# Optimization experiments

Measured on AMD Instinct MI355X. Metric: run time of the kernel, lower is better.

Reference implementation:

```python
"""One layer of a hybrid bidirectional encoder trunk applied to two request groups that share the same weights.

Inputs:  x_prompt (BATCH, SEQ, D_MODEL), x_sample (DEC_BATCH, DEC_SEQ, D_MODEL),
         p_prompt (DEPTH, BATCH, SEQ, 256), p_sample (DEPTH, DEC_BATCH, DEC_SEQ, 256), weights.
Outputs: (y_prompt (BATCH, SEQ, D_MODEL), y_sample (DEC_BATCH, DEC_SEQ, D_MODEL)).

Layer: h = RMSNorm(x); z = h @ W_in (single combined projection, columns split between
the RWKV-7 branch, the 2-D neighbourhood-attention branch and the two merge gates);
branch outputs are projected to D_MODEL, merged by per-channel sigmoid gates, passed
through one output projection and added to x; then RMSNorm + SwiGLU FFN residual; then
the gated per-layer input embedding is added. A final RMSNorm closes the trunk.
"""
import jax, jax.numpy as jnp
from jax import lax
import numpy as np

D_MODEL = 1024
BATCH = 1
SEQ = 16384
DEPTH = 1
DEC_BATCH = 16
DEC_SEQ = 2048

HEAD_DIM = 64
RWKV_WIDTH = D_MODEL // 2
RWKV_HEADS = RWKV_WIDTH // HEAD_DIM
NA_WIDTH = D_MODEL // 2
NA_HEADS = NA_WIDTH // HEAD_DIM
DECAY_LORA = 64
AAA_LORA = 64
GATE_LORA = 128
GRID_W = 64
NA_ROWS = 8
NA_COLS = 16
D_FF = -(-8 * D_MODEL // (3 * 256)) * 256
PLE_DIM = 256
NORM_EPS = 1e-6
GN_EPS = 64e-5
RWKV_SIZES = (RWKV_WIDTH, RWKV_WIDTH, RWKV_WIDTH, DECAY_LORA, DECAY_LORA, AAA_LORA, AAA_LORA, GATE_LORA)
RWKV_SPLITS = tuple(int(s) for s in np.cumsum(RWKV_SIZES)[:-1])
RWKV_IN = sum(RWKV_SIZES)
NA_IN = 3 * NA_WIDTH
GATE_IN = 2 * D_MODEL
D_IN = RWKV_IN + NA_IN + GATE_IN


def rmsnorm(x, g):
    xf = x.astype(jnp.float32)
    y = xf * lax.rsqrt(jnp.mean(xf * xf, axis=-1, keepdims=True) + NORM_EPS)
    return (y * g.astype(jnp.float32)).astype(x.dtype)


def centred_shift(z, mu_prev, mu_next):
    zp = jnp.pad(z[:, :-1], ((0, 0), (1, 0), (0, 0)))
    zn = jnp.pad(z[:, 1:], ((0, 0), (0, 1), (0, 0)))
    return z + mu_prev * (zp - z) + mu_next * (zn - z)


def wkv7_scan(r, w, k, v, a, b, reverse):
    """Directional RWKV-7 recurrence. Inputs (B, T, H, N) float32; returns (B, T, H, N).
    State S (B, H, N_v, N_k): S <- S diag(w) + (S a) b^T + v k^T ; y = S r.
    Forward reads the state including token t, backward reads it before adding t."""
    B, T, H, N = r.shape
    xs = tuple(jnp.moveaxis(t, 1, 0) for t in (r, w, k, v, a, b))

    def step(S, inp):
        r_t, w_t, k_t, v_t, a_t, b_t = inp
        S_new = (S * w_t[:, :, None, :]
                 + jnp.einsum('bhvk,bhk->bhv', S, a_t)[..., None] * b_t[:, :, None, :]
                 + v_t[..., None] * k_t[:, :, None, :])
        y = jnp.einsum('bhvk,bhk->bhv', S if reverse else S_new, r_t)
        return S_new, y

    S0 = jnp.zeros((B, H, N, N), jnp.float32)
    _, ys = lax.scan(step, S0, xs, reverse=reverse)
    return jnp.moveaxis(ys, 0, 1)


def rwkv7_branch(z, L):
    """z: (B, T, RWKV_IN) projected columns -> (B, T, RWKV_WIDTH)."""
    B, T, _ = z.shape
    f32 = jnp.float32
    z = centred_shift(z, L['mu_prev'], L['mu_next'])
    r, k, v, wd_f, wd_b, ad_f, ad_b, gd = jnp.split(z, RWKV_SPLITS, axis=-1)
    r, k, v = r.astype(f32), k.astype(f32), v.astype(f32)

    def decay(wd, w0, w2):
        w = -jax.nn.softplus(-(w0.astype(f32) + (jnp.tanh(wd) @ w2).astype(f32))) - 0.5
        return jnp.exp(-jnp.exp(w))

    def rate(ad, a0, a2):
        return jax.nn.sigmoid(a0.astype(f32) + (ad @ a2).astype(f32))

    w_f = decay(wd_f, L['w0_f'], L['w2_f'])
    w_b = decay(wd_b, L['w0_b'], L['w2_b'])
    a_f = rate(ad_f, L['a0_f'], L['a2_f'])
    a_b = rate(ad_b, L['a0_b'], L['a2_b'])
    g = (jax.nn.sigmoid(gd) @ L['g2']).astype(f32)
    k_a = L['k_a'].astype(f32)
    k_f = k * (1.0 + (a_f - 1.0) * k_a)
    k_b = k * (1.0 + (a_b - 1.0) * k_a)

    hd = lambda t: t.reshape(B, T, RWKV_HEADS, HEAD_DIM)
    kk = hd(k * L['k_k'].astype(f32))
    kk = kk / jnp.maximum(jnp.sqrt(jnp.sum(kk * kk, axis=-1, keepdims=True)), 1e-12)
    rh, vh = hd(r), hd(v)
    o = (wkv7_scan(rh, hd(w_f), hd(k_f), vh, -kk, kk * hd(a_f), False)
         + wkv7_scan(rh, hd(w_b), hd(k_b), vh, -kk, kk * hd(a_b), True))
    mu = jnp.mean(o, axis=-1, keepdims=True)
    var = jnp.mean(jnp.square(o - mu), axis=-1, keepdims=True)
    o = (o - mu) * lax.rsqrt(var + GN_EPS)
    o = o.reshape(B, T, RWKV_WIDTH) * L['lnx_w'].astype(f32) + L['lnx_b'].astype(f32)
    bonus = jnp.sum(rh * hd(0.5 * (k_f + k_b)) * L['r_k'].astype(f32), axis=-1, keepdims=True) * vh
    o = o + bonus.reshape(B, T, RWKV_WIDTH)
    return (o * g).astype(z.dtype)


def neighbourhood_attention(q, k, v, rpb):
    """q, k, v: (B, T, NA_WIDTH); rpb: (NA_HEADS, 2*NA_ROWS-1, 2*NA_COLS-1).
    Each token at grid (row, col) attends to the kh x NA_COLS window of neighbours,
    clamped inside the grid. Returns (B, T, NA_WIDTH)."""
    B, T, _ = q.shape
    rows = T // GRID_W
    kh = min(NA_ROWS, rows)
    shp = (B, rows, GRID_W, NA_HEADS, HEAD_DIM)
    q, k, v = q.reshape(shp), k.reshape(shp), v.reshape(shp)
    row_start = jnp.clip(jnp.arange(rows) - kh // 2, 0, rows - kh)
    cols = jnp.arange(GRID_W)
    col_idx = (jnp.clip(cols - NA_COLS // 2, 0, GRID_W - NA_COLS)[:, None]
               + jnp.arange(NA_COLS)[None, :])
    dc_idx = col_idx - cols[:, None] + (NA_COLS - 1)
    col_bias = rpb.astype(jnp.float32)[:, :, dc_idx]
    scale = HEAD_DIM ** -0.5

    def row_block(r):
        rs = row_start[r]
        kr = lax.dynamic_slice_in_dim(k, rs, kh, axis=1)[:, :, col_idx]
        vr = lax.dynamic_slice_in_dim(v, rs, kh, axis=1)[:, :, col_idx]
        qr = lax.dynamic_index_in_dim(q, r, axis=1, keepdims=False)
        s = jnp.einsum('bwhd,biwjhd->bhwij', qr, kr).astype(jnp.float32) * scale
        dr = rs + jnp.arange(kh) - r + (NA_ROWS - 1)
        bias = jnp.take(col_bias, dr, axis=1)
        s = s + jnp.transpose(bias, (0, 2, 1, 3))[None]
        p = jax.nn.softmax(s.reshape(B, NA_HEADS, GRID_W, kh * NA_COLS), axis=-1)
        p = p.reshape(s.shape).astype(v.dtype)
        return jnp.einsum('bhwij,biwjhd->bwhd', p, vr)

    out = lax.map(row_block, jnp.arange(rows))
    return jnp.moveaxis(out, 0, 1).reshape(B, T, NA_WIDTH)


def encoder_layer(x, p, L):
    h = rmsnorm(x, L['g_mix'])
    z = h @ L['w_in']
    z_rwkv = z[..., :RWKV_IN]
    z_na = z[..., RWKV_IN:RWKV_IN + NA_IN]
    z_gate = z[..., RWKV_IN + NA_IN:]
    u_a = rwkv7_branch(z_rwkv, L)
    q, k, v = jnp.split(z_na, 3, axis=-1)
    u_n = neighbourhood_attention(q, k, v, L['rpb'])
    gate_a, gate_n = jnp.split(jax.nn.sigmoid(z_gate), 2, axis=-1)
    m = gate_a * (u_a @ L['w_br_a']) + gate_n * (u_n @ L['w_br_n'])
    x = x + m @ L['w_out']
    h = rmsnorm(x, L['g_ffn'])
    x = x + (jax.nn.silu(h @ L['w_gate']) * (h @ L['w_up'])) @ L['w_down']
    x = x + (p @ L['w_ple']) * jax.nn.sigmoid(rmsnorm(x, L['g_ple']) @ L['w_pg'])
    return x


def trunk(x, p, layers, g_final):
    for i in range(DEPTH):
        L = {name: arr[i] for name, arr in layers.items()}
        x = encoder_layer(x, p[i], L)
    return rmsnorm(x, g_final)


def setup_inputs(seed: int = 0) -> dict:
    key = jax.random.key(seed)
    ks = iter(jax.random.split(key, 40))

    def nrm(shape, scale):
        return scale * jax.random.normal(next(ks), shape, jnp.float32)

    def gain(shape):
        return 1.0 + nrm(shape, 0.02)

    def unif(shape, lo, hi):
        return jax.random.uniform(next(ks), shape, jnp.float32, lo, hi)

    return {
        'x_prompt': nrm((BATCH, SEQ, D_MODEL), 1.0),
        'x_sample': nrm((DEC_BATCH, DEC_SEQ, D_MODEL), 1.0),
        'p_prompt': nrm((DEPTH, BATCH, SEQ, PLE_DIM), 1.0),
        'p_sample': nrm((DEPTH, DEC_BATCH, DEC_SEQ, PLE_DIM), 1.0),
        'g_mix': gain((DEPTH, D_MODEL)),
        'w_in': nrm((DEPTH, D_MODEL, D_IN), D_MODEL ** -0.5),
        'mu_prev': unif((DEPTH, RWKV_IN), 0.0, 0.5),
        'mu_next': unif((DEPTH, RWKV_IN), 0.0, 0.5),
        'w0_f': unif((DEPTH, RWKV_WIDTH), -5.0, -1.0),
        'w2_f': nrm((DEPTH, DECAY_LORA, RWKV_WIDTH), 0.3 * DECAY_LORA ** -0.5),
        'w0_b': unif((DEPTH, RWKV_WIDTH), -5.0, -1.0),
        'w2_b': nrm((DEPTH, DECAY_LORA, RWKV_WIDTH), 0.3 * DECAY_LORA ** -0.5),
        'a0_f': nrm((DEPTH, RWKV_WIDTH), 0.1),
        'a2_f': nrm((DEPTH, AAA_LORA, RWKV_WIDTH), 0.5 * AAA_LORA ** -0.5),
        'a0_b': nrm((DEPTH, RWKV_WIDTH), 0.1),
        'a2_b': nrm((DEPTH, AAA_LORA, RWKV_WIDTH), 0.5 * AAA_LORA ** -0.5),
        'g2': nrm((DEPTH, GATE_LORA, RWKV_WIDTH), GATE_LORA ** -0.5),
        'k_k': 0.85 + nrm((DEPTH, RWKV_WIDTH), 0.02),
        'k_a': gain((DEPTH, RWKV_WIDTH)),
        'r_k': nrm((DEPTH, RWKV_HEADS, HEAD_DIM), 0.1),
        'lnx_w': gain((DEPTH, RWKV_WIDTH)),
        'lnx_b': nrm((DEPTH, RWKV_WIDTH), 0.01),
        'rpb': nrm((DEPTH, NA_HEADS, 2 * NA_ROWS - 1, 2 * NA_COLS - 1), 0.1),
        'w_br_a': nrm((DEPTH, RWKV_WIDTH, D_MODEL), RWKV_WIDTH ** -0.5),
        'w_br_n': nrm((DEPTH, NA_WIDTH, D_MODEL), NA_WIDTH ** -0.5),
        'w_out': nrm((DEPTH, D_MODEL, D_MODEL), D_MODEL ** -0.5),
        'g_ffn': gain((DEPTH, D_MODEL)),
        'w_gate': nrm((DEPTH, D_MODEL, D_FF), D_MODEL ** -0.5),
        'w_up': nrm((DEPTH, D_MODEL, D_FF), D_MODEL ** -0.5),
        'w_down': nrm((DEPTH, D_FF, D_MODEL), D_FF ** -0.5),
        'g_ple': gain((DEPTH, D_MODEL)),
        'w_ple': nrm((DEPTH, PLE_DIM, D_MODEL), PLE_DIM ** -0.5),
        'w_pg': nrm((DEPTH, D_MODEL, D_MODEL), D_MODEL ** -0.5),
        'g_final': gain((D_MODEL,)),
    }


def reference(x_prompt, x_sample, p_prompt, p_sample, g_mix, w_in, mu_prev, mu_next,
              w0_f, w2_f, w0_b, w2_b, a0_f, a2_f, a0_b, a2_b, g2, k_k, k_a, r_k,
              lnx_w, lnx_b, rpb, w_br_a, w_br_n, w_out, g_ffn, w_gate, w_up, w_down,
              g_ple, w_ple, w_pg, g_final):
    layers = {
        'g_mix': g_mix, 'w_in': w_in, 'mu_prev': mu_prev, 'mu_next': mu_next,
        'w0_f': w0_f, 'w2_f': w2_f, 'w0_b': w0_b, 'w2_b': w2_b,
        'a0_f': a0_f, 'a2_f': a2_f, 'a0_b': a0_b, 'a2_b': a2_b,
        'g2': g2, 'k_k': k_k, 'k_a': k_a, 'r_k': r_k, 'lnx_w': lnx_w, 'lnx_b': lnx_b,
        'rpb': rpb, 'w_br_a': w_br_a, 'w_br_n': w_br_n, 'w_out': w_out,
        'g_ffn': g_ffn, 'w_gate': w_gate, 'w_up': w_up, 'w_down': w_down,
        'g_ple': g_ple, 'w_ple': w_ple, 'w_pg': w_pg,
    }
    y_prompt = trunk(x_prompt, p_prompt, layers, g_final)
    y_sample = trunk(x_sample, p_sample, layers, g_final)
    return (y_prompt, y_sample)
```

## Files before the change

### kernel.hip

```cpp
#include <hip/hip_runtime.h>
#include <hip/hip_cooperative_groups.h>
#include <cstdio>
#include <cstdint>
namespace cg = cooperative_groups;

#ifndef SKIP_SCAN
#define SKIP_SCAN 0
#endif
#ifndef SKIP_NA
#define SKIP_NA 0
#endif
#ifndef REP_SCAN
#define REP_SCAN 0
#endif
#ifndef REP_MISC
#define REP_MISC 0
#endif
#ifndef REP_NA
#define REP_NA 0
#endif
#ifndef REP_SYNC
#define REP_SYNC 0
#endif
#ifndef KSTAGGER
#define KSTAGGER 1
#endif
#ifndef REP_GEMM
#define REP_GEMM 0
#endif
#ifndef MK_MULTI
#define MK_MULTI 0
#endif

#define DEV __device__ __forceinline__
#define VT ((int)(threadIdx.x & 255))
#define VB ((int)(blockIdx.x * 2 + (threadIdx.x >> 8)))
#define VG ((int)(gridDim.x * 2))

typedef unsigned short bf16_t;
typedef short bf16x8 __attribute__((ext_vector_type(8)));
typedef short bf16x4 __attribute__((ext_vector_type(4)));
typedef float f32x4 __attribute__((ext_vector_type(4)));
typedef float f32x2 __attribute__((ext_vector_type(2)));
typedef unsigned u32x4 __attribute__((ext_vector_type(4)));
typedef unsigned u32x2 __attribute__((ext_vector_type(2)));

constexpr int NT = 49152, NTP = 16384, DM = 1024, ZW = 3456, DFF = 2816;
constexpr int CH = 256, NCHUNK = NT / CH, NSUB = CH / 16;
constexpr int NPH = 13;

constexpr size_t OFF_WIN_T = 4096;
constexpr size_t OFF_WBRA_T = OFF_WIN_T + (size_t)5504 * 1024 * 2;
constexpr size_t OFF_WBRN_T = OFF_WBRA_T + (size_t)1024 * 512 * 2;
constexpr size_t OFF_WOUT_T = OFF_WBRN_T + (size_t)1024 * 512 * 2;
constexpr size_t OFF_WGATE_T = OFF_WOUT_T + (size_t)1024 * 1024 * 2;
constexpr size_t OFF_WUP_T = OFF_WGATE_T + (size_t)2816 * 1024 * 2;
constexpr size_t OFF_WDOWN_T = OFF_WUP_T + (size_t)2816 * 1024 * 2;
constexpr size_t OFF_WPLE_T = OFF_WDOWN_T + (size_t)2816 * 1024 * 2;
constexpr size_t OFF_WPG_T = OFF_WPLE_T + (size_t)1024 * 256 * 2;
constexpr size_t OFF_HMIX = OFF_WPG_T + (size_t)1024 * 1024 * 2;
constexpr size_t OFF_Z = OFF_HMIX + (size_t)NT * 1024 * 2;
constexpr size_t OFF_UA = OFF_Z + (size_t)NT * ZW * 2;
constexpr size_t OFF_LORA = OFF_UA + (size_t)NT * 512 * 2;
constexpr size_t WS_END1 = OFF_LORA + 196608 * 2;
constexpr size_t OFF_X1 = OFF_HMIX;
constexpr size_t OFF_ACT = OFF_X1 + (size_t)NT * 1024 * 4;
constexpr size_t WS_END2 = OFF_ACT + (size_t)NT * DFF * 2;
static_assert(WS_END1 <= 536870912ull && WS_END2 <= 536870912ull, "workspace");
constexpr size_t OUT_PBF = (size_t)NT * 1024 * 2;

constexpr int LDS_BYTES = 131072;

struct Params {
    const float* in[34];
    float* out;
    unsigned char* ws;
    int ph_lo, ph_hi;
};

typedef __bf16 bf16x2n __attribute__((ext_vector_type(2)));
DEV unsigned pk2(float lo, float hi) { const f32x2 v = {lo, hi}; return __builtin_bit_cast(unsigned, __builtin_convertvector(v, bf16x2n)); }
DEV float bf_lo(unsigned u) { return __uint_as_float(u << 16); }
DEV float bf_hi(unsigned u) { return __uint_as_float(u & 0xffff0000u); }
DEV f32x4 ld4bf(const bf16_t* p) { u32x2 u = *(const u32x2*)p; return (f32x4){bf_lo(u.x), bf_hi(u.x), bf_lo(u.y), bf_hi(u.y)}; }
DEV void st4bf(bf16_t* p, f32x4 v) { u32x2 u; u.x = pk2(v[0], v[1]); u.y = pk2(v[2], v[3]); *(u32x2*)p = u; }
DEV float wave_sum(float v) {
#pragma unroll
    for (int o = 32; o > 0; o >>= 1) v += __shfl_xor(v, o);
    return v;
}
DEV float dpp_x1(float v) { return __int_as_float(__builtin_amdgcn_update_dpp(0, __float_as_int(v), 0xB1, 0xF, 0xF, true)); }
DEV float dpp_x2(float v) { return __int_as_float(__builtin_amdgcn_update_dpp(0, __float_as_int(v), 0x4E, 0xF, 0xF, true)); }
DEV float dpp_hm(float v) { return __int_as_float(__builtin_amdgcn_update_dpp(0, __float_as_int(v), 0x141, 0xF, 0xF, true)); }
DEV float dpp_rm(float v) { return __int_as_float(__builtin_amdgcn_update_dpp(0, __float_as_int(v), 0x140, 0xF, 0xF, true)); }
DEV float sum16(float v) { v += dpp_x1(v); v += dpp_x2(v); v += dpp_hm(v); v += dpp_rm(v); return v; }
DEV float sigmoidf_(float x) { return __builtin_amdgcn_rcpf(1.f + __expf(-x)); }
DEV const float* xrow(const Params& p, int t) { return t < NTP ? p.in[0] + (size_t)t * DM : p.in[1] + (size_t)(t - NTP) * DM; }
DEV const float* prow(const Params& p, int t) { return t < NTP ? p.in[2] + (size_t)t * 256 : p.in[3] + (size_t)(t - NTP) * 256; }

template <int rmode = 0>
DEV void transpose_tile(const float* __restrict__ W, int K, int N, bf16_t* __restrict__ Wt, int tile, float* lds) {
    const int ntn = N / 64, kb = tile / ntn, nb = tile % ntn, k0 = kb * 64, n0 = nb * 64, tid = VT;
#pragma unroll
    for (int i = 0; i < 16; ++i) { const int kk = (tid >> 6) + 4 * i; lds[kk * 65 + (tid & 63)] = W[(size_t)(k0 + kk) * N + n0 + (tid & 63)]; }
    __syncthreads();
    const int n = tid >> 2, kq = tid & 3;
    unsigned w[8];
#pragma unroll
    for (int j = 0; j < 8; ++j) w[j] = pk2(lds[(kq * 16 + 2 * j) * 65 + n], lds[(kq * 16 + 2 * j + 1) * 65 + n]);
    const int nsrc = n0 + n, nrow = rmode == 0 ? nsrc : ((nsrc >> 4) * 32 + (nsrc & 15) + (rmode == 2 ? 16 : 0));
    u32x4* dst = (u32x4*)(Wt + (size_t)nrow * K + k0 + kq * 16);
    dst[0] = (u32x4){w[0], w[1], w[2], w[3]};
    dst[1] = (u32x4){w[4], w[5], w[6], w[7]};
    __syncthreads();
}

DEV void norm_row_bf16(const float* __restrict__ src, const float* __restrict__ g, bf16_t* __restrict__ dst, int lane) {
    f32x4 v[4]; float s = 0.f;
#pragma unroll
    for (int j = 0; j < 4; ++j) { v[j] = *(const f32x4*)(src + j * 256 + lane * 4); s += v[j][0] * v[j][0] + v[j][1] * v[j][1] + v[j][2] * v[j][2] + v[j][3] * v[j][3]; }
    s = wave_sum(s);
    const float r = 1.0f / sqrtf(s * (1.f / 1024.f) + 1e-6f);
#pragma unroll
    for (int j = 0; j < 4; ++j) { const f32x4 gg = *(const f32x4*)(g + j * 256 + lane * 4); st4bf(dst + j * 256 + lane * 4, v[j] * r * gg); }
}
DEV void norm_row_f32(const float* __restrict__ src, const float* __restrict__ g, float* __restrict__ dst, int lane) {
    f32x4 v[4]; float s = 0.f;
#pragma unroll
    for (int j = 0; j < 4; ++j) { v[j] = *(const f32x4*)(src + j * 256 + lane * 4); s += v[j][0] * v[j][0] + v[j][1] * v[j][1] + v[j][2] * v[j][2] + v[j][3] * v[j][3]; }
    s = wave_sum(s);
    const float r = 1.0f / sqrtf(s * (1.f / 1024.f) + 1e-6f);
#pragma unroll
    for (int j = 0; j < 4; ++j) { const f32x4 gg = *(const f32x4*)(g + j * 256 + lane * 4); *(f32x4*)(dst + j * 256 + lane * 4) = v[j] * r * gg; }
}

DEV void phase0(const Params& p, unsigned char* ldsb) {
    float* lds = (float*)ldsb;
    constexpr int T0 = 16 * 86, T1 = 8 * 16, T2 = 8 * 16, T3 = 16 * 16, T4 = 16 * 44, T5 = 16 * 44, T6 = 44 * 16, T7 = 4 * 16, T8 = 16 * 16;
    constexpr int NTILES = T0 + T1 + T2 + T3 + T4 + T5 + T6 + T7 + T8 + 48;
    for (int it = VB; it < NTILES; it += VG) {
        int r = it;
        if (r < T0) { transpose_tile(p.in[5], 1024, 5504, (bf16_t*)(p.ws + OFF_WIN_T), r, lds); continue; } r -= T0;
        if (r < T1) { transpose_tile(p.in[23], 512, 1024, (bf16_t*)(p.ws + OFF_WBRA_T), r, lds); continue; } r -= T1;
        if (r < T2) { transpose_tile(p.in[24], 512, 1024, (bf16_t*)(p.ws + OFF_WBRN_T), r, lds); continue; } r -= T2;
        if (r < T3) { transpose_tile(p.in[25], 1024, 1024, (bf16_t*)(p.ws + OFF_WOUT_T), r, lds); continue; } r -= T3;
        if (r < T4) { transpose_tile<1>(p.in[27], 1024, 2816, (bf16_t*)(p.ws + OFF_WGATE_T), r, lds); continue; } r -= T4;
        if (r < T5) { transpose_tile<2>(p.in[28], 1024, 2816, (bf16_t*)(p.ws + OFF_WGATE_T), r, lds); continue; } r -= T5;
        if (r < T6) { transpose_tile(p.in[29], 2816, 1024, (bf16_t*)(p.ws + OFF_WDOWN_T), r, lds); continue; } r -= T6;
        if (r < T7) { transpose_tile(p.in[31], 256, 1024, (bf16_t*)(p.ws + OFF_WPLE_T), r, lds); continue; } r -= T7;
        if (r < T8) { transpose_tile(p.in[32], 1024, 1024, (bf16_t*)(p.ws + OFF_WPG_T), r, lds); continue; } r -= T8;
        bf16_t* lb = (bf16_t*)(p.ws + OFF_LORA);
        if (r < 8) { transpose_tile(p.in[9], 64, 512, lb, r, lds); continue; } r -= 8;
        if (r < 8) { transpose_tile(p.in[11], 64, 512, lb + 32768, r, lds); continue; } r -= 8;
        if (r < 8) { transpose_tile(p.in[13], 64, 512, lb + 65536, r, lds); continue; } r -= 8;
        if (r < 8) { transpose_tile(p.in[15], 64, 512, lb + 98304, r, lds); continue; } r -= 8;
        transpose_tile(p.in[16], 128, 512, lb + 131072, r, lds);
    }
    const int wave = VT >> 6, lane = VT & 63;
    bf16_t* hmix = (bf16_t*)(p.ws + OFF_HMIX);
    for (int t = VB * 4 + wave; t < NT; t += VG * 4) norm_row_bf16(xrow(p, t), p.in[4], hmix + (size_t)t * DM, lane);
}

DEV void gemm_acc(f32x4 (&acc)[4][4], const bf16_t* __restrict__ A, int lda, const bf16_t* __restrict__ Bt, int ldb, int K, unsigned char* lds) {
    const int tid = VT, wid = tid >> 6, lane = tid & 63, wr = wid >> 1, wc = wid & 1, fr = lane & 15, fq = lane >> 4;
    const int lr = tid >> 3, lc = tid & 7;
    const bf16_t* ga = A + (size_t)lr * lda + lc * 8;
    const bf16_t* gb = Bt + (size_t)lr * ldb + lc * 8;
    const size_t sa32 = (size_t)32 * lda, sb32 = (size_t)32 * ldb;
    const int soff = lr * 128 + ((lc ^ (lr & 7)) << 4);
    u32x4 ra[4], rb[4];
    const int nk = K >> 6;
#pragma unroll
    for (int i = 0; i < 4; ++i) { ra[i] = *(const u32x4*)(ga + i * sa32); rb[i] = *(const u32x4*)(gb + i * sb32); }
#pragma unroll
    for (int i = 0; i < 4; ++i) { *(u32x4*)(lds + soff + i * 4096) = ra[i]; *(u32x4*)(lds + 16384 + soff + i * 4096) = rb[i]; }
    __syncthreads();
#pragma unroll 1
    for (int kt = 0; kt < nk; ++kt) {
        const bool more = (kt + 1) < nk;
        if (more) {
#pragma unroll
            for (int i = 0; i < 4; ++i) { ra[i] = *(const u32x4*)(ga + i * sa32 + (kt + 1) * 64); rb[i] = *(const u32x4*)(gb + i * sb32 + (kt + 1) * 64); }
        }
        const unsigned char* sa = lds + (kt & 1) * 32768;
        const unsigned char* sb = sa + 16384;
#pragma unroll
        for (int ks = 0; ks < 2; ++ks) {
            bf16x8 af[4], bfr[4];
            const int ch = ((ks * 4 + fq) ^ (fr & 7)) << 4;
#pragma unroll
            for (int m = 0; m < 4; ++m) af[m] = *(const bf16x8*)(sa + (wr * 64 + m * 16 + fr) * 128 + ch);
#pragma unroll
            for (int n = 0; n < 4; ++n) bfr[n] = *(const bf16x8*)(sb + (wc * 64 + n * 16 + fr) * 128 + ch);
#pragma unroll
            for (int m = 0; m < 4; ++m)
#pragma unroll
                for (int n = 0; n < 4; ++n) acc[m][n] = __builtin_amdgcn_mfma_f32_16x16x32_bf16(bfr[n], af[m], acc[m][n], 0, 0, 0);
        }
        if (more) {
            unsigned char* d = lds + ((kt + 1) & 1) * 32768;
#pragma unroll
            for (int i = 0; i < 4; ++i) { *(u32x4*)(d + soff + i * 4096) = ra[i]; *(u32x4*)(d + 16384 + soff + i * 4096) = rb[i]; }
        }
        __syncthreads();
    }
}
DEV void zero_acc(f32x4 (&acc)[4][4]) {
#pragma unroll
    for (int m = 0; m < 4; ++m)
#pragma unroll
        for (int n = 0; n < 4; ++n) acc[m][n] = (f32x4){0.f, 0.f, 0.f, 0.f};
}

struct TileIter {
    int ntn, per_xcd, i, step, x, rows_x;
    DEV void init(int ntm, int ntn_) {
        ntn = ntn_;
        if ((gridDim.x & 7) == 0 && (ntm & 63) == 0) { x = blockIdx.x & 7; i = (int)(blockIdx.x >> 3) * 2 + (int)(threadIdx.x >> 8); step = (int)(gridDim.x >> 3) * 2; rows_x = ntm >> 3; per_xcd = rows_x * ntn; }
        else { x = -1; i = VB; step = VG; rows_x = ntm; per_xcd = ntm * ntn; }
    }
    DEV bool next(int& tm, int& tn) {
// ... 584 lines not shown
    float sum = 0.f;
#pragma unroll
    for (int i = 0; i < 8; ++i)
#pragma unroll
        for (int kb = 0; kb < 3; ++kb)
#pragma unroll
            for (int j = 0; j < 4; ++j) { const float e = __expf(sc[i][kb][j] - mx); sc[i][kb][j] = e; sum += e; }
    sum += __shfl_xor(sum, 16); sum += __shfl_xor(sum, 32);
    const float inv = 1.f / sum;
    f32x4 oacc[4];
#pragma unroll
    for (int dt = 0; dt < 4; ++dt) oacc[dt] = (f32x4){0.f, 0.f, 0.f, 0.f};
#pragma unroll
    for (int i = 0; i < 8; ++i) {
        unsigned* vts = (unsigned*)(vt + (i & 1) * (64 * 72));
#pragma unroll
        for (int e = 0; e < 4; ++e) {
            const unsigned a = vr[i % 3][0][e], b2 = vr[i % 3][1][e];
            vts[((dg * 8 + 2 * e) * 72 + 2 * kp) >> 1] = (a & 0xffffu) | (b2 << 16);
            vts[((dg * 8 + 2 * e + 1) * 72 + 2 * kp) >> 1] = (a >> 16) | (b2 & 0xffff0000u);
        }
        if (i + 3 < 8) { vr[i % 3][0] = *(const u32x4*)(vbase + (size_t)(i + 3) * 64 * ZW); vr[i % 3][1] = *(const u32x4*)(vbase + (size_t)(i + 3) * 64 * ZW + ZW); }
        __syncthreads();
        const bf16_t* vtr = vt + (i & 1) * (64 * 72);
#pragma unroll
        for (int kb = 0; kb < 3; ++kb) {
            u32x2 pu; pu.x = pk2(sc[i][kb][0], sc[i][kb][1]); pu.y = pk2(sc[i][kb][2], sc[i][kb][3]);
            const bf16x4 pb = __builtin_bit_cast(bf16x4, pu);
#pragma unroll
            for (int dt = 0; dt < 4; ++dt) {
                const bf16x4 a = *(const bf16x4*)(vtr + (dt * 16 + fr) * 72 + (kb0 + kb) * 16 + fq * 4);
                oacc[dt] = __builtin_amdgcn_mfma_f32_16x16x16bf16_1k(a, pb, oacc[dt], 0, 0, 0);
            }
        }
    }
    __syncthreads();
    bf16_t* dstp = to_ua ? (bf16_t*)(p.ws + OFF_UA) + (size_t)qtok * 512 + h * 64 : z + (size_t)qtok * ZW + 1920 + h * 64;
#pragma unroll
    for (int dt = 0; dt < 4; ++dt) st4bf(dstp + dt * 16 + fq * 4, oacc[dt] * inv);
}

DEV void phase2(const Params& p, unsigned char* lds) {
    constexpr int N_L1 = NCHUNK * 16;
    for (int it = VB; it < N_L1; it += VG) {
        if (!SKIP_SCAN) { l1_item(p, it, lds); if (REP_SCAN) { __syncthreads(); l1_item(p, it, lds); } }
        __syncthreads();
    }
}
DEV void phase4(const Params& p, unsigned char* lds) {
    for (int it = VB; it < NCHUNK * 8; it += VG) { l3_item(p, it, lds); __syncthreads(); if (REP_SCAN) { l3_item(p, it, lds); __syncthreads(); } }
}

DEV void tile256_put(unsigned char* lds, int rl, int cl, u32x2 u) { *(u32x2*)(lds + rl * 512 + (((cl >> 3) ^ (rl & 31)) << 4) + ((cl & 7) << 1)) = u; }
DEV void tile256_flush(unsigned char* lds, bf16_t* dst, int ld, int row0, int col0, int oz) {
    __syncthreads();
#pragma unroll
    for (int k = 0; k < 16; ++k) {
        const int idx = (int)threadIdx.x + 512 * k + oz, rl = idx >> 5, ch = idx & 31;
        const u32x4 v = *(const u32x4*)(lds + rl * 512 + ((ch ^ (rl & 31)) << 4));
        *(u32x4*)(dst + (size_t)(row0 + rl) * ld + col0 + ch * 8) = v;
    }
    __syncthreads();
}

template <bool ADD>
DEV void tile256_gate_bf16(unsigned char* lds, const bf16_t* gate, const bf16_t* addend, bf16_t* dst, int ld, const f32x4 (&acc)[8][4], int oz) {
    const int tid = threadIdx.x, wid = tid >> 6, lane = tid & 63, wr = wid >> 2, wc = wid & 3, fr = lane & 15, fq = lane >> 4;
#pragma unroll
    for (int half = 0; half < 2; ++half) {
        asm volatile("s_waitcnt vmcnt(0)" ::: "memory");
#pragma unroll 2
        for (int i = 0; i < 8; ++i) {
            const int r0 = wid * 16 + 2 * i + oz, rl = r0 + (lane >> 5);
            const size_t go = (size_t)(half * 128 + rl) * ld + (((lane & 31) ^ (rl & 31)) << 3);
            __builtin_amdgcn_global_load_lds((const unsigned*)(gate + go), (unsigned*)(lds + r0 * 512), 16, 0, 0);
            if (ADD) __builtin_amdgcn_global_load_lds((const unsigned*)(addend + go), (unsigned*)(lds + 65536 + r0 * 512), 16, 0, 0);
        }
        asm volatile("s_waitcnt vmcnt(0)" ::: "memory");
        __syncthreads();
        if (wr == half) {
#pragma unroll
            for (int m = 0; m < 8; ++m)
#pragma unroll
                for (int n = 0; n < 4; ++n) {
                    const int rl = m * 16 + fr + oz, cl = wc * 64 + n * 16 + fq * 4;
                    unsigned char* q = lds + rl * 512 + (((cl >> 3) ^ (rl & 31)) << 4) + ((cl & 7) << 1);
                    const u32x2 gu = *(const u32x2*)q;
                    f32x4 v = (f32x4){bf_lo(gu.x), bf_hi(gu.x), bf_lo(gu.y), bf_hi(gu.y)} * acc[m][n];
                    if (ADD) { const u32x2 mu = *(const u32x2*)(q + 65536); v += (f32x4){bf_lo(mu.x), bf_hi(mu.x), bf_lo(mu.y), bf_hi(mu.y)}; }
                    u32x2 o; o.x = pk2(v[0], v[1]); o.y = pk2(v[2], v[3]);
                    *(u32x2*)q = o;
                }
        }
        __syncthreads();
#pragma unroll 4
        for (int k = 0; k < 8; ++k) {
            const int idx = tid + 512 * k + oz, rl = idx >> 5, ch = idx & 31;
            const u32x4 v = *(const u32x4*)(lds + rl * 512 + ((ch ^ (rl & 31)) << 4));
            *(u32x4*)(dst + (size_t)(half * 128 + rl) * ld + ch * 8) = v;
        }
        __syncthreads();
    }
}

DEV void phase5(const Params& p, unsigned char* lds_all) {
    const bf16_t* hmix = (const bf16_t*)(p.ws + OFF_HMIX);
    const bf16_t* wt = (const bf16_t*)(p.ws + OFF_WIN_T);
    const bf16_t* wa = (const bf16_t*)(p.ws + OFF_WBRA_T);
    const bf16_t* wn = (const bf16_t*)(p.ws + OFF_WBRN_T);
    const bf16_t* ua = (const bf16_t*)(p.ws + OFF_UA);
    const bf16_t* z = (const bf16_t*)(p.ws + OFF_Z);
    bf16_t* mb = (bf16_t*)p.out;
    bf16_t* tb = (bf16_t*)((unsigned char*)p.out + OUT_PBF);
    TileIter256 ti; ti.init(NT / 256, 4);
    for (int tm_, tn_; ti.next(tm_, tn_);) {
        const int row0 = tm_ * 256, col0 = tn_ * 256;
        EPI256_COORDS
        f32x4 acc[8][4];
        zero_acc256(acc); gemm256_acc(acc, hmix + (size_t)row0 * DM, DM, wt + (size_t)(ZW + col0) * DM, DM, DM, lds_all);
        int oz1; asm volatile("s_mov_b32 %0, 0" : "=s"(oz1));
#pragma unroll
        for (int m = 0; m < 8; ++m)
#pragma unroll
            for (int n = 0; n < 4; ++n) {
                f32x4 v;
#pragma unroll
                for (int j = 0; j < 4; ++j) v[j] = sigmoidf_(acc[m][n][j]);
                u32x2 u; u.x = pk2(v[0], v[1]); u.y = pk2(v[2], v[3]);
                tile256_put(lds_all, wr_ * 128 + m * 16 + fr_ + oz1, wc_ * 64 + n * 16 + fq_ * 4, u);
            }
        tile256_flush(lds_all, mb, DM, row0, col0, oz1);
        zero_acc256(acc); gemm256_acc(acc, ua + (size_t)row0 * 512, 512, wa + (size_t)col0 * 512, 512, 512, lds_all);
        int oz2; asm volatile("s_mov_b32 %0, 0" : "=s"(oz2));
        { bf16_t* mt = mb + (size_t)row0 * DM + col0; tile256_gate_bf16<false>(lds_all, mt, mt, mt, DM, acc, oz2); }
        zero_acc256(acc); gemm256_acc(acc, hmix + (size_t)row0 * DM, DM, wt + (size_t)(ZW + 1024 + col0) * DM, DM, DM, lds_all);
        int oz3; asm volatile("s_mov_b32 %0, 0" : "=s"(oz3));
#pragma unroll
        for (int m = 0; m < 8; ++m)
#pragma unroll
            for (int n = 0; n < 4; ++n) {
                f32x4 v;
#pragma unroll
                for (int j = 0; j < 4; ++j) v[j] = sigmoidf_(acc[m][n][j]);
                u32x2 u; u.x = pk2(v[0], v[1]); u.y = pk2(v[2], v[3]);
                tile256_put(lds_all, wr_ * 128 + m * 16 + fr_ + oz3, wc_ * 64 + n * 16 + fq_ * 4, u);
            }
        tile256_flush(lds_all, tb, DM, row0, col0, oz3);
        zero_acc256(acc); gemm256_acc(acc, z + (size_t)row0 * ZW + 1920, ZW, wn + (size_t)col0 * 512, 512, 512, lds_all);
        int oz4; asm volatile("s_mov_b32 %0, 0" : "=s"(oz4));
        { bf16_t* mt = mb + (size_t)row0 * DM + col0; tile256_gate_bf16<true>(lds_all, tb + (size_t)row0 * DM + col0, mt, mt, DM, acc, oz4); }
    }
}

template <bool GATE = false>
DEV void tile256_resid_f32(unsigned char* lds, const float* src, float* dst, const f32x4 (&acc)[8][4], int oz, const bf16_t* gate = nullptr) {
    const int tid = threadIdx.x, wid = tid >> 6, lane = tid & 63, wr = wid >> 2, wc = wid & 3, fr = lane & 15, fq = lane >> 4;
#pragma unroll
    for (int half = 0; half < 2; ++half) {
        asm volatile("s_waitcnt vmcnt(0)" ::: "memory");
#pragma unroll 2
        for (int i = 0; i < 16; ++i) {
            const int rl = wid * 16 + i + oz;
            const float* g = src + (size_t)(half * 128 + rl) * DM + ((lane ^ (rl & 63)) << 2);
            __builtin_amdgcn_global_load_lds((const unsigned*)g, (unsigned*)(lds + rl * 1024), 16, 0, 0);
        }
        asm volatile("s_waitcnt vmcnt(0)" ::: "memory");
        __syncthreads();
        if (wr == half) {
#pragma unroll
            for (int m = 0; m < 8; ++m)
#pragma unroll
                for (int n = 0; n < 4; ++n) {
                    const int rl = m * 16 + fr + oz, ch = (wc * 64 + n * 16 + fq * 4) >> 2;
                    f32x4* q = (f32x4*)(lds + rl * 1024 + ((ch ^ (rl & 63)) << 4));
                    f32x4 a = acc[m][n];
                    if (GATE) a = a * ld4bf(gate + (size_t)(half * 128 + rl) * DM + ch * 4);
                    *q = *q + a;
                }
        }
        __syncthreads();
#pragma unroll 4
        for (int k = 0; k < 16; ++k) {
            const int idx = tid + 512 * k + oz, rl = idx >> 6, ch = idx & 63;
            const f32x4 v = *(const f32x4*)(lds + rl * 1024 + ((ch ^ (rl & 63)) << 4));
            *(f32x4*)(dst + (size_t)(half * 128 + rl) * DM + ch * 4) = v;
        }
        __syncthreads();
    }
}

DEV void phase6(const Params& p, unsigned char* lds_all) {
    const bf16_t* mb = (const bf16_t*)p.out;
    const bf16_t* wo = (const bf16_t*)(p.ws + OFF_WOUT_T);
    float* x1 = (float*)(p.ws + OFF_X1);
    TileIter256 ti; ti.init(NT / 256, 4);
    for (int tm_, tn_; ti.next(tm_, tn_);) {
        const int row0 = tm_ * 256, col0 = tn_ * 256;
        f32x4 acc[8][4]; zero_acc256(acc);
        gemm256_acc(acc, mb + (size_t)row0 * DM, DM, wo + (size_t)col0 * DM, DM, DM, lds_all);
        int oz; asm volatile("s_mov_b32 %0, 0" : "=s"(oz));
        tile256_resid_f32(lds_all, xrow(p, row0) + col0, x1 + (size_t)row0 * DM + col0, acc, oz);
    }
}

DEV void phase_norm(const Params& p, const float* g, bool with_p) {
    const float* x1 = (const float*)(p.ws + OFF_X1);
    bf16_t* hb = (bf16_t*)p.out;
    const int wave = VT >> 6, lane = VT & 63;
    for (int t = VB * 4 + wave; t < NT; t += VG * 4) {
        norm_row_bf16(x1 + (size_t)t * DM, g, hb + (size_t)t * DM, lane);
        if (with_p) {
            bf16_t* pb = (bf16_t*)((unsigned char*)p.out + OUT_PBF);
            const f32x4 v = *(const f32x4*)(prow(p, t) + lane * 4);
            st4bf(pb + (size_t)t * 256 + lane * 4, v);
        }
    }
}

DEV void phase8(const Params& p, unsigned char* lds_all) {
    const bf16_t* h2 = (const bf16_t*)p.out;
    const bf16_t* wgu = (const bf16_t*)(p.ws + OFF_WGATE_T);
    bf16_t* act = (bf16_t*)(p.ws + OFF_ACT);
    TileIter256 ti; ti.init(NT / 256, 2 * DFF / 256);
    for (int tm_, tn_; ti.next(tm_, tn_);) {
        const int row0 = tm_ * 256, col0 = tn_ * 256;
        f32x4 acc[8][4]; zero_acc256(acc);
        gemm256_acc(acc, h2 + (size_t)row0 * DM, DM, wgu + (size_t)col0 * DM, DM, DM, lds_all);
        EPI256_COORDS
        int oz; asm volatile("s_mov_b32 %0, 0" : "=s"(oz));
#pragma unroll
        for (int m = 0; m < 8; ++m)
#pragma unroll
            for (int q = 0; q < 2; ++q) {
                f32x4 v;
#pragma unroll
                for (int j = 0; j < 4; ++j) { const float gq = acc[m][2 * q][j]; v[j] = gq * sigmoidf_(gq) * acc[m][2 * q + 1][j]; }
                const int rl = wr_ * 128 + m * 16 + fr_ + oz, cl = wc_ * 32 + q * 16 + fq_ * 4;
                u32x2 u; u.x = pk2(v[0], v[1]); u.y = pk2(v[2], v[3]);
                *(u32x2*)(lds_all + rl * 256 + (((cl >> 3) ^ (rl & 15)) << 4) + ((cl & 7) << 1)) = u;
            }
        __syncthreads();
#pragma unroll
        for (int k = 0; k < 8; ++k) {
            const int idx = tid_ + 512 * k + oz, rl = idx >> 4, ch = idx & 15;
            const u32x4 v = *(const u32x4*)(lds_all + rl * 256 + ((ch ^ (rl & 15)) << 4));
            *(u32x4*)(act + (size_t)(row0 + rl) * DFF + tn_ * 128 + ch * 8) = v;
        }
        __syncthreads();
    }
}

DEV void phase9(const Params& p, unsigned char* lds_all) {
    const bf16_t* act = (const bf16_t*)(p.ws + OFF_ACT);
    const bf16_t* wd = (const bf16_t*)(p.ws + OFF_WDOWN_T);
    float* x1 = (float*)(p.ws + OFF_X1);
    TileIter256 ti; ti.init(NT / 256, 4);
    for (int tm_, tn_; ti.next(tm_, tn_);) {
        const int row0 = tm_ * 256, col0 = tn_ * 256;
        f32x4 acc[8][4]; zero_acc256(acc);
        gemm256_acc(acc, act + (size_t)row0 * DFF, DFF, wd + (size_t)col0 * DFF, DFF, DFF, lds_all);
        int oz; asm volatile("s_mov_b32 %0, 0" : "=s"(oz));
        float* xt = x1 + (size_t)row0 * DM + col0;
        tile256_resid_f32(lds_all, xt, xt, acc, oz);
    }
}

DEV void phase11(const Params& p, unsigned char* lds_all) {
    const bf16_t* h3 = (const bf16_t*)p.out;
    const bf16_t* pb = (const bf16_t*)((const unsigned char*)p.out + OUT_PBF);
    const bf16_t* wp = (const bf16_t*)(p.ws + OFF_WPLE_T);
    const bf16_t* wg = (const bf16_t*)(p.ws + OFF_WPG_T);
    bf16_t* tb = (bf16_t*)(p.ws + OFF_ACT);
    float* x1 = (float*)(p.ws + OFF_X1);
    TileIter256 ti; ti.init(NT / 256, 4);
    for (int tm_, tn_; ti.next(tm_, tn_);) {
        const int row0 = tm_ * 256, col0 = tn_ * 256;
        EPI256_COORDS
        f32x4 acc[8][4];
        zero_acc256(acc); gemm256_acc(acc, h3 + (size_t)row0 * DM, DM, wg + (size_t)col0 * DM, DM, DM, lds_all);
        int oz1; asm volatile("s_mov_b32 %0, 0" : "=s"(oz1));
#pragma unroll
        for (int m = 0; m < 8; ++m)
#pragma unroll
            for (int n = 0; n < 4; ++n) {
                f32x4 v;
#pragma unroll
                for (int j = 0; j < 4; ++j) v[j] = sigmoidf_(acc[m][n][j]);
                u32x2 u; u.x = pk2(v[0], v[1]); u.y = pk2(v[2], v[3]);
                tile256_put(lds_all, wr_ * 128 + m * 16 + fr_ + oz1, wc_ * 64 + n * 16 + fq_ * 4, u);
            }
        tile256_flush(lds_all, tb, DM, row0, col0, oz1);
        zero_acc256(acc); gemm256_acc(acc, pb + (size_t)row0 * 256, 256, wp + (size_t)col0 * 256, 256, 256, lds_all);
        int oz2; asm volatile("s_mov_b32 %0, 0" : "=s"(oz2));
        { float* xt = x1 + (size_t)row0 * DM + col0; tile256_resid_f32<true>(lds_all, xt, xt, acc, oz2, tb + (size_t)row0 * DM + col0); }
    }
}

DEV void phase12(const Params& p) {
    const float* x1 = (const float*)(p.ws + OFF_X1);
    const int wave = VT >> 6, lane = VT & 63;
    for (int t = VB * 4 + wave; t < NT; t += VG * 4) norm_row_f32(x1 + (size_t)t * DM, p.in[33], p.out + (size_t)t * DM, lane);
}

DEV void fast_barrier(unsigned* cnt, unsigned target) {
    asm volatile("s_waitcnt vmcnt(0)" ::: "memory");
    __syncthreads();
    if (threadIdx.x == 0) {
        __builtin_amdgcn_fence(__ATOMIC_RELEASE, "agent");
        asm volatile("s_waitcnt vmcnt(0)" ::: "memory");
        __hip_atomic_fetch_add(cnt, 1u, __ATOMIC_RELAXED, __HIP_MEMORY_SCOPE_AGENT);
        while (__hip_atomic_load(cnt, __ATOMIC_RELAXED, __HIP_MEMORY_SCOPE_AGENT) < target) __builtin_amdgcn_s_sleep(1);
        __builtin_amdgcn_fence(__ATOMIC_ACQUIRE, "agent");
        asm volatile("s_waitcnt vmcnt(0)" ::: "memory");
    }
    __syncthreads();
}

__global__ void __launch_bounds__(512) mega(Params p) {
    extern __shared__ __attribute__((aligned(16))) unsigned char lds_all[];
    unsigned char* lds = lds_all + (threadIdx.x >> 8) * 65536;
    cg::grid_group grid = cg::this_grid();
#define PH(n) if (p.ph_lo <= (n) && (n) < p.ph_hi)
#define GS(n) if (p.ph_lo <= (n) && (n) + 1 < p.ph_hi) { if ((n) == 0) grid.sync(); else fast_barrier((unsigned*)p.ws, (unsigned)(n) * gridDim.x); }
    PH(0) { phase0(p, lds); if (REP_MISC) { __syncthreads(); phase0(p, lds); } }
    GS(0)
    PH(1) { phase1(p, lds_all); if (REP_GEMM) phase1(p, lds_all); }
    GS(1)
    PH(2) phase2(p, lds);
    GS(2)
    PH(3) phase_l2(p, lds);
    GS(3)
    PH(4) { if (!SKIP_SCAN) phase4(p, lds); }
    GS(4)
    PH(5) { phase5(p, lds_all); if (REP_GEMM) phase5(p, lds_all); }
    GS(5)
    PH(6) { phase6(p, lds_all); if (REP_GEMM) phase6(p, lds_all); }
    GS(6)
    PH(7) { phase_norm(p, p.in[26], true); if (REP_MISC) phase_norm(p, p.in[26], true); }
    GS(7)
    PH(8) { phase8(p, lds_all); if (REP_GEMM) phase8(p, lds_all); }
    GS(8)
    PH(9) phase9(p, lds_all);
    GS(9)
    PH(10) { phase_norm(p, p.in[30], false); if (REP_MISC) phase_norm(p, p.in[30], false); }
    GS(10)
    PH(11) phase11(p, lds_all);
    GS(11)
    PH(12) { phase12(p); if (REP_MISC) phase12(p); }
}

extern "C" void kernel_launch(void* const* d_in, const int* in_sizes, int n_in, void* d_out, int out_size, void* d_ws, size_t ws_size, hipStream_t stream) {
    static int grid_blocks = 0;
    if (!grid_blocks) {
        int dev = 0, cus = 0, per_cu = 0;
        hipGetDevice(&dev);
        hipDeviceGetAttribute(&cus, hipDeviceAttributeMultiprocessorCount, dev);
        hipFuncSetAttribute((const void*)mega, hipFuncAttributeMaxDynamicSharedMemorySize, LDS_BYTES);
        hipOccupancyMaxActiveBlocksPerMultiprocessor(&per_cu, (const void*)mega, 512, LDS_BYTES);
        if (per_cu < 1) per_cu = 1;
        if (per_cu > 1) per_cu = 1;
        grid_blocks = cus * per_cu;
        if (n_in != 34 || ws_size < WS_END1 || ws_size < WS_END2) fprintf(stderr, "kernel_launch: unexpected n_in %d / ws %zu\n", n_in, ws_size);
    }
    hipMemsetAsync(d_ws, 0, 256, stream);
    Params p{};
    for (int i = 0; i < 34; ++i) p.in[i] = (const float*)d_in[i];
    p.out = (float*)d_out;
    p.ws = (unsigned char*)d_ws;
#if MK_MULTI
    for (int ph = 0; ph < NPH; ++ph) {
        p.ph_lo = ph; p.ph_hi = ph + 1;
        hipLaunchKernelGGL(mega, dim3(grid_blocks), dim3(512), LDS_BYTES, stream, p);
    }
#else
    p.ph_lo = 0; p.ph_hi = NPH;
    void* args[] = {&p};
    hipError_t e = hipLaunchCooperativeKernel((const void*)mega, dim3(grid_blocks), dim3(512), args, LDS_BYTES, stream);
    if (e != hipSuccess) fprintf(stderr, "cooperative launch failed: %s (grid %d)\n", hipGetErrorString(e), grid_blocks);
#endif
}
```

Measured before the change: 4.987 ms.

## Fuse PLE-gate RMSNorm into down-proj epilogue and drop the norm phase

The down-projection residual epilogue now also writes a gain-scaled, unnormalised bf16 copy of the new residual and per-tile partial sums of squares. The PLE gate GEMM applies the reciprocal RMS as a per-row scale on its accumulator, so the standalone normalisation phase and its grid barrier work go away. The PLE residual add is rewritten as direct register-to-global stores instead of staging through LDS. The norm becomes deferred (GEMM on unnormalised input, scaled afterwards), which changes rounding, and each epilogue now does extra wave reductions and writes.

```diff
diff --git a/kernel.hip b/kernel.hip
--- a/kernel.hip
+++ b/kernel.hip
@@ -63,10 +63,12 @@
 constexpr size_t OFF_UA = OFF_Z + (size_t)NT * ZW * 2;
 constexpr size_t OFF_LORA = OFF_UA + (size_t)NT * 512 * 2;
 constexpr size_t WS_END1 = OFF_LORA + 196608 * 2;
+constexpr size_t OFF_RSS = WS_END1;
+constexpr size_t WS_END3 = OFF_RSS + (size_t)NT * 4 * 4;
 constexpr size_t OFF_X1 = OFF_HMIX;
 constexpr size_t OFF_ACT = OFF_X1 + (size_t)NT * 1024 * 4;
 constexpr size_t WS_END2 = OFF_ACT + (size_t)NT * DFF * 2;
-static_assert(WS_END1 <= 536870912ull && WS_END2 <= 536870912ull, "workspace");
+static_assert(WS_END1 <= 536870912ull && WS_END2 <= 536870912ull && WS_END3 <= 536870912ull, "workspace");
 constexpr size_t OUT_PBF = (size_t)NT * 1024 * 2;
 
 constexpr int LDS_BYTES = 131072;
@@ -957,8 +959,9 @@
     }
 }
 
-template <bool GATE = false>
-DEV void tile256_resid_f32(unsigned char* lds, const float* src, float* dst, const f32x4 (&acc)[8][4], int oz, const bf16_t* gate = nullptr) {
+template <bool NORM = false>
+DEV void tile256_resid_f32(unsigned char* lds, const float* src, float* dst, const f32x4 (&acc)[8][4], int oz,
+                           bf16_t* hu = nullptr, const float* gain = nullptr, float* rss = nullptr) {
     const int tid = threadIdx.x, wid = tid >> 6, lane = tid & 63, wr = wid >> 2, wc = wid & 3, fr = lane & 15, fq = lane >> 4;
 #pragma unroll
     for (int half = 0; half < 2; ++half) {
@@ -978,17 +981,22 @@
                 for (int n = 0; n < 4; ++n) {
                     const int rl = m * 16 + fr + oz, ch = (wc * 64 + n * 16 + fq * 4) >> 2;
                     f32x4* q = (f32x4*)(lds + rl * 1024 + ((ch ^ (rl & 63)) << 4));
-                    f32x4 a = acc[m][n];
-                    if (GATE) a = a * ld4bf(gate + (size_t)(half * 128 + rl) * DM + ch * 4);
-                    *q = *q + a;
+                    *q = *q + acc[m][n];
                 }
         }
         __syncthreads();
+        f32x4 g4 = (f32x4){0.f, 0.f, 0.f, 0.f};
+        if (NORM) g4 = *(const f32x4*)(gain + lane * 4);
 #pragma unroll 4
         for (int k = 0; k < 16; ++k) {
             const int idx = tid + 512 * k + oz, rl = idx >> 6, ch = idx & 63;
             const f32x4 v = *(const f32x4*)(lds + rl * 1024 + ((ch ^ (rl & 63)) << 4));
             *(f32x4*)(dst + (size_t)(half * 128 + rl) * DM + ch * 4) = v;
+            if (NORM) {
+                st4bf(hu + (size_t)(half * 128 + rl) * DM + ch * 4, v * g4);
+                const float ss = wave_sum((v[0] * v[0] + v[1] * v[1]) + (v[2] * v[2] + v[3] * v[3]));
+                if (lane == 0) rss[(size_t)(half * 128 + rl) * 4] = ss;
+            }
         }
         __syncthreads();
     }
@@ -1066,7 +1074,8 @@
         gemm256_acc(acc, act + (size_t)row0 * DFF, DFF, wd + (size_t)col0 * DFF, DFF, DFF, lds_all);
         int oz; asm volatile("s_mov_b32 %0, 0" : "=s"(oz));
         float* xt = x1 + (size_t)row0 * DM + col0;
-        tile256_resid_f32(lds_all, xt, xt, acc, oz);
+        tile256_resid_f32<true>(lds_all, xt, xt, acc, oz, (bf16_t*)p.out + (size_t)row0 * DM + col0, p.in[30] + col0,
+                                (float*)(p.ws + OFF_RSS) + (size_t)row0 * 4 + tn_);
     }
 }
 
@@ -1085,19 +1094,33 @@
         zero_acc256(acc); gemm256_acc(acc, h3 + (size_t)row0 * DM, DM, wg + (size_t)col0 * DM, DM, DM, lds_all);
         int oz1; asm volatile("s_mov_b32 %0, 0" : "=s"(oz1));
 #pragma unroll
-        for (int m = 0; m < 8; ++m)
+        for (int m = 0; m < 8; ++m) {
+            const f32x4 sq = *(const f32x4*)((const float*)(p.ws + OFF_RSS) + (size_t)(EPI256_ROW(m) + oz1) * 4);
+            const float rs = 1.0f / sqrtf(((sq[0] + sq[1]) + (sq[2] + sq[3])) * (1.f / 1024.f) + 1e-6f);
 #pragma unroll
             for (int n = 0; n < 4; ++n) {
                 f32x4 v;
 #pragma unroll
-                for (int j = 0; j < 4; ++j) v[j] = sigmoidf_(acc[m][n][j]);
+                for (int j = 0; j < 4; ++j) v[j] = sigmoidf_(acc[m][n][j] * rs);
                 u32x2 u; u.x = pk2(v[0], v[1]); u.y = pk2(v[2], v[3]);
                 tile256_put(lds_all, wr_ * 128 + m * 16 + fr_ + oz1, wc_ * 64 + n * 16 + fq_ * 4, u);
             }
+        }
         tile256_flush(lds_all, tb, DM, row0, col0, oz1);
         zero_acc256(acc); gemm256_acc(acc, pb + (size_t)row0 * 256, 256, wp + (size_t)col0 * 256, 256, 256, lds_all);
         int oz2; asm volatile("s_mov_b32 %0, 0" : "=s"(oz2));
-        { float* xt = x1 + (size_t)row0 * DM + col0; tile256_resid_f32<true>(lds_all, xt, xt, acc, oz2, tb + (size_t)row0 * DM + col0); }
+        const float* __restrict__ xin = x1; float* __restrict__ xo = x1;
+        __builtin_amdgcn_sched_barrier(0);
+#pragma unroll
+        for (int m = 0; m < 8; ++m) {
+            __builtin_amdgcn_sched_barrier(0);
+            const size_t ro = (size_t)(EPI256_ROW(m) + oz2) * DM;
+            f32x4 t[4], g[4];
+#pragma unroll
+            for (int n = 0; n < 4; ++n) { t[n] = *(const f32x4*)(xin + ro + EPI256_COL(n)); g[n] = ld4bf(tb + ro + EPI256_COL(n)); }
+#pragma unroll
+            for (int n = 0; n < 4; ++n) *(f32x4*)(xo + ro + EPI256_COL(n)) = t[n] + acc[m][n] * g[n];
+        }
     }
 }
 
@@ -1147,7 +1170,7 @@
     GS(8)
     PH(9) phase9(p, lds_all);
     GS(9)
-    PH(10) { phase_norm(p, p.in[30], false); if (REP_MISC) phase_norm(p, p.in[30], false); }
+    PH(10) { }
     GS(10)
     PH(11) phase11(p, lds_all);
     GS(11)
```

Result: no change. 4.945 ms (-0.8%).
